# Kernel tuning notes

Hardware: AMD Instinct MI355X
Metric: run time of the kernel (lower is better)

The kernel has to match this reference:

```python
import math
import jax, jax.numpy as jnp
from jax import lax


D_MODEL = 1024
BATCH = 8
SEQ = 4096
DEPTH = 1
DEC_BATCH = 2
DEC_SEQ = 8192

HEAD_DIM = 64
N_ATTN_HEADS = 8
ATTN_WIDTH = N_ATTN_HEADS * HEAD_DIM
ROT_DIM = HEAD_DIM // 4
ROPE_THETA = 500000.0
DILATED_PATTERNS = ((128, 1), (512, 4), (2048, 16))
N_SSM_HEADS = 8
SSM_HEAD_DIM = 64
SSM_WIDTH = N_SSM_HEADS * SSM_HEAD_DIM
SSM_GROUPS = 2
D_STATE = 128
CONV_K = 5
CHUNK = 128
CONV_CH = SSM_WIDTH + 2 * SSM_GROUPS * D_STATE
MIX_WIDTH = ATTN_WIDTH + SSM_WIDTH
IN_SIZES = (ATTN_WIDTH, ATTN_WIDTH, ATTN_WIDTH, SSM_WIDTH, SSM_WIDTH,
            SSM_GROUPS * D_STATE, SSM_GROUPS * D_STATE, N_SSM_HEADS, N_SSM_HEADS)
IN_WIDTH = 3 * ATTN_WIDTH + 2 * SSM_WIDTH + 2 * SSM_GROUPS * D_STATE + 2 * N_SSM_HEADS
N_EXPERTS = 16
CAPACITY_FACTOR = 2
D_FF_EXPERT = 2816
ALPHA = (2.0 * DEPTH) ** 0.25
BETA = (8.0 * DEPTH) ** -0.25
LN_EPS = 1e-5
RMS_EPS = 1e-5


def layer_norm(x, g, b):
    xf = x.astype(jnp.float32)
    mu = jnp.mean(xf, axis=-1, keepdims=True)
    var = jnp.mean(jnp.square(xf - mu), axis=-1, keepdims=True)
    return ((xf - mu) * lax.rsqrt(var + LN_EPS) * g.astype(jnp.float32) + b.astype(jnp.float32)).astype(x.dtype)


def partial_rotary(t, pos):
    half = ROT_DIM // 2
    inv = ROPE_THETA ** (-jnp.arange(half, dtype=jnp.float32) * 2.0 / ROT_DIM)
    ang = pos.astype(jnp.float32)[:, None] * inv[None, :]
    cos = jnp.cos(ang)[None, :, None, :].astype(t.dtype)
    sin = jnp.sin(ang)[None, :, None, :].astype(t.dtype)
    t1 = t[..., :half]
    t2 = t[..., half:ROT_DIM]
    return jnp.concatenate([t1 * cos - t2 * sin, t2 * cos + t1 * sin, t[..., ROT_DIM:]], axis=-1)


def dilated_window_attention(q, k, v, window, dil):
    b, s, h, e = q.shape
    half = window // (2 * dil)
    L = s // dil
    nb = -(-L // half)
    Lp = nb * half

    def to_sub(t):
        t = t.reshape(b, L, dil, h, e).transpose(0, 2, 1, 3, 4)
        t = jnp.pad(t, ((0, 0), (0, 0), (0, Lp - L), (0, 0), (0, 0)))
        return t.reshape(b, dil, nb, half, h, e)

    def band(t):
        tp = jnp.pad(t, ((0, 0), (0, 0), (1, 1), (0, 0), (0, 0), (0, 0)))
        return jnp.concatenate([tp[:, :, :-2], tp[:, :, 1:-1], tp[:, :, 2:]], axis=3)

    qs = to_sub(q)
    kb = band(to_sub(k))
    vb = band(to_sub(v))
    qpos = jnp.arange(nb)[:, None] * half + jnp.arange(half)[None, :]
    kpos = (jnp.arange(nb)[:, None] - 1) * half + jnp.arange(3 * half)[None, :]
    mask = ((jnp.abs(qpos[:, :, None] - kpos[:, None, :]) <= half)
            & (kpos[:, None, :] >= 0) & (kpos[:, None, :] < L))
    scores = jnp.einsum('bdnqhe,bdnkhe->bdnhqk', qs, kb,
                        preferred_element_type=jnp.float32) * (e ** -0.5)
    scores = jnp.where(mask[None, None, :, None], scores, -jnp.inf)
    lse = jax.nn.logsumexp(scores, axis=-1)
    p = jnp.exp(scores - lse[..., None])
    o = jnp.einsum('bdnhqk,bdnkhe->bdnqhe', p, vb.astype(jnp.float32))
    o = o.reshape(b, dil, Lp, h, e)[:, :, :L].transpose(0, 2, 1, 3, 4).reshape(b, s, h, e)
    lse = lse.transpose(0, 1, 2, 4, 3).reshape(b, dil, Lp, h)[:, :, :L]
    lse = lse.transpose(0, 2, 1, 3).reshape(b, s, h)
    return o, lse


def centred_dwconv(u, w, bias):
    out = lax.conv_general_dilated(u, w[:, None, :].astype(u.dtype), window_strides=(1,),
                                   padding=[(CONV_K // 2, CONV_K // 2)],
                                   dimension_numbers=('NWC', 'WIO', 'NWC'),
                                   feature_group_count=u.shape[-1])
    return out + bias.astype(u.dtype)


def ssd_scan(x, dt, A, Bm, Cm):
    b, s, h, p = x.shape
    g = Bm.shape[2]
    r = h // g
    n = Bm.shape[3]
    nc = s // CHUNK
    xc = x.astype(jnp.float32).reshape(b, nc, CHUNK, g, r, p)
    dtc = dt.reshape(b, nc, CHUNK, g, r)
    Bc = Bm.astype(jnp.float32).reshape(b, nc, CHUNK, g, n)
    Cc = Cm.astype(jnp.float32).reshape(b, nc, CHUNK, g, n)
    a_cs = jnp.cumsum(dtc * A.reshape(g, r), axis=2)
    xdt = xc * dtc[..., None]
    diff = a_cs[:, :, :, None] - a_cs[:, :, None, :]
    tri = jnp.tril(jnp.ones((CHUNK, CHUNK), dtype=bool))[:, :, None, None]
    Lm = jnp.exp(jnp.where(tri, diff, -jnp.inf))
    cb = jnp.einsum('bclgn,bcsgn->bclsg', Cc, Bc)
    y_diag = jnp.einsum('bclsgr,bcsgrp->bclgrp', cb[..., None] * Lm, xdt)
    decay_to_end = jnp.exp(a_cs[:, :, -1:] - a_cs)
    states = jnp.einsum('bclgn,bclgr,bclgrp->bcgrpn', Bc, decay_to_end, xdt)
    chunk_decay = jnp.exp(a_cs[:, :, -1])

    def step(prev, inp):
        st, dec = inp
        return prev * dec[..., None, None] + st, prev

    init = jnp.zeros((b, g, r, p, n), jnp.float32)
    _, prev_states = lax.scan(step, init, (states.swapaxes(0, 1), chunk_decay.swapaxes(0, 1)))
    prev_states = prev_states.swapaxes(0, 1)
    y_off = jnp.einsum('bclgn,bcgrpn,bclgr->bclgrp', Cc, prev_states, jnp.exp(a_cs))
    return (y_diag + y_off).reshape(b, s, h, p)


def hybrid_mixer(x, w_in, conv_w, conv_b, dt_bias, a_log, d_skip, ssm_norm_w, w_out):
    b, s, _ = x.shape
    proj = x @ w_in
    cuts = []
    acc = 0
    for sz in IN_SIZES[:-1]:
        acc += sz
        cuts.append(acc)
    q, k, v, z, xs, Bs, Cs, dtf, dtb = jnp.split(proj, cuts, axis=-1)

    pos = jnp.arange(s)
    q = partial_rotary(q.reshape(b, s, N_ATTN_HEADS, HEAD_DIM), pos)
    k = partial_rotary(k.reshape(b, s, N_ATTN_HEADS, HEAD_DIM), pos)
    v = v.reshape(b, s, N_ATTN_HEADS, HEAD_DIM)
    outs = []
    lses = []
    for window, dil in DILATED_PATTERNS:
        o_i, l_i = dilated_window_attention(q, k, v, window, dil)
        outs.append(o_i)
        lses.append(l_i)
    wts = jax.nn.softmax(jnp.stack(lses, axis=0), axis=0)
    attn = jnp.sum(wts[..., None] * jnp.stack(outs, axis=0), axis=0)
    attn = attn.reshape(b, s, ATTN_WIDTH).astype(x.dtype)

    xBC = jax.nn.silu(centred_dwconv(jnp.concatenate([xs, Bs, Cs], axis=-1), conv_w, conv_b))
    xs, Bs, Cs = jnp.split(xBC, [SSM_WIDTH, SSM_WIDTH + SSM_GROUPS * D_STATE], axis=-1)
    xh = xs.reshape(b, s, N_SSM_HEADS, SSM_HEAD_DIM)
    Bg = Bs.reshape(b, s, SSM_GROUPS, D_STATE)
    Cg = Cs.reshape(b, s, SSM_GROUPS, D_STATE)
    dtb32 = dt_bias.astype(jnp.float32)
    dt_f = jax.nn.softplus(dtf.astype(jnp.float32) + dtb32[0])
    dt_b = jax.nn.softplus(dtb.astype(jnp.float32) + dtb32[1])
    A = -jnp.exp(a_log.astype(jnp.float32))
    rev = lambda t: jnp.flip(t, axis=1)
    y_f = ssd_scan(xh, dt_f, A[0], Bg, Cg)
    y_b = rev(ssd_scan(rev(xh), rev(dt_b), A[1], rev(Bg), rev(Cg)))
    y = y_f + y_b + d_skip.astype(jnp.float32)[:, None] * xh.astype(jnp.float32)
    y = y.reshape(b, s, SSM_WIDTH) * jax.nn.silu(z.astype(jnp.float32))
    y = y * lax.rsqrt(jnp.mean(jnp.square(y), axis=-1, keepdims=True) + RMS_EPS) * ssm_norm_w.astype(jnp.float32)

    return jnp.concatenate([attn, y.astype(x.dtype)], axis=-1) @ w_out


def expert_choice_ffn(x, w_router, w_gate, w_up, w_down):
    b, s, d = x.shape
    T = b * s
    cap = CAPACITY_FACTOR * T // N_EXPERTS
    h = x.reshape(T, d)
    aff = jax.nn.softmax((h @ w_router).astype(jnp.float32), axis=-1)
    gate_vals, tok_idx = lax.top_k(aff.T, cap)
    xg = h[tok_idx]
    hid = jax.nn.silu(jnp.einsum('ecd,edf->ecf', xg, w_gate)) * jnp.einsum('ecd,edf->ecf', xg, w_up)
    out = jnp.einsum('ecf,efd->ecd', hid, w_down) * gate_vals[..., None].astype(x.dtype)
    y = jnp.zeros_like(h).at[tok_idx.reshape(-1)].add(out.reshape(-1, d))
    return y.reshape(b, s, d)


def setup_inputs(seed: int = 0) -> dict:
    key = jax.random.key(seed)
    ks = jax.random.split(key, 20)
    f32 = jnp.float32
    x_prompt = jax.random.normal(ks[0], (BATCH, SEQ, D_MODEL), f32)
    x_sample = jax.random.normal(ks[1], (DEC_BATCH, DEC_SEQ, D_MODEL), f32)
    w_in = jax.random.normal(ks[2], (DEPTH, D_MODEL, IN_WIDTH), f32) * D_MODEL ** -0.5
    conv_w = jax.random.normal(ks[3], (DEPTH, CONV_K, CONV_CH), f32) * CONV_K ** -0.5
    conv_b = 0.02 * jax.random.normal(ks[4], (DEPTH, CONV_CH), f32)
    u = jax.random.uniform(ks[5], (DEPTH, 2, N_SSM_HEADS), f32)
    dt0 = jnp.exp(u * (math.log(0.1) - math.log(1e-3)) + math.log(1e-3))
    dt_bias = dt0 + jnp.log(-jnp.expm1(-dt0))
    a_log = jnp.log(jax.random.uniform(ks[6], (DEPTH, 2, N_SSM_HEADS), f32, minval=1.0, maxval=16.0))
    d_skip = 1.0 + 0.1 * jax.random.normal(ks[7], (DEPTH, N_SSM_HEADS), f32)
    ssm_norm_w = 1.0 + 0.1 * jax.random.normal(ks[8], (DEPTH, SSM_WIDTH), f32)
    w_out = jax.random.normal(ks[9], (DEPTH, MIX_WIDTH, D_MODEL), f32) * (MIX_WIDTH ** -0.5) * BETA
    ln1_g = 1.0 + 0.1 * jax.random.normal(ks[10], (DEPTH, D_MODEL), f32)
    ln1_b = 0.02 * jax.random.normal(ks[11], (DEPTH, D_MODEL), f32)
    w_router = jax.random.normal(ks[12], (DEPTH, D_MODEL, N_EXPERTS), f32) * D_MODEL ** -0.5
    w_gate = jax.random.normal(ks[13], (DEPTH, N_EXPERTS, D_MODEL, D_FF_EXPERT), f32) * D_MODEL ** -0.5
    w_up = jax.random.normal(ks[14], (DEPTH, N_EXPERTS, D_MODEL, D_FF_EXPERT), f32) * D_MODEL ** -0.5
    w_down = jax.random.normal(ks[15], (DEPTH, N_EXPERTS, D_FF_EXPERT, D_MODEL), f32) * (D_FF_EXPERT ** -0.5) * BETA
    ln2_g = 1.0 + 0.1 * jax.random.normal(ks[16], (DEPTH, D_MODEL), f32)
    ln2_b = 0.02 * jax.random.normal(ks[17], (DEPTH, D_MODEL), f32)
    return {'x_prompt': x_prompt, 'x_sample': x_sample, 'w_in': w_in, 'conv_w': conv_w,
            'conv_b': conv_b, 'dt_bias': dt_bias, 'a_log': a_log, 'd_skip': d_skip,
            'ssm_norm_w': ssm_norm_w, 'w_out': w_out, 'ln1_g': ln1_g, 'ln1_b': ln1_b,
            'w_router': w_router, 'w_gate': w_gate, 'w_up': w_up, 'w_down': w_down,
            'ln2_g': ln2_g, 'ln2_b': ln2_b}


def reference(x_prompt, x_sample, w_in, conv_w, conv_b, dt_bias, a_log, d_skip, ssm_norm_w,
              w_out, ln1_g, ln1_b, w_router, w_gate, w_up, w_down, ln2_g, ln2_b):
    def trunk(x):
        for l in range(DEPTH):
            mix = hybrid_mixer(x, w_in[l], conv_w[l], conv_b[l], dt_bias[l], a_log[l],
                               d_skip[l], ssm_norm_w[l], w_out[l])
            x = layer_norm(ALPHA * x + mix, ln1_g[l], ln1_b[l])
            ffn = expert_choice_ffn(x, w_router[l], w_gate[l], w_up[l], w_down[l])
            x = layer_norm(ALPHA * x + ffn, ln2_g[l], ln2_b[l])
        return x

    y_prompt = trunk(x_prompt)
    y_sample = trunk(x_sample)
    return (y_prompt, y_sample)
```

## Files before the change

### kernel.hip

```cpp
#include <hip/hip_runtime.h>
#include <hip/hip_cooperative_groups.h>
#include <cstdio>
#include <cstdint>
namespace cg = cooperative_groups;

#define DI __device__ __forceinline__
#define LAS __attribute__((address_space(3)))
typedef unsigned short bf16_t;
typedef short bf16x8 __attribute__((ext_vector_type(8)));
typedef short s16x4 __attribute__((ext_vector_type(4)));
typedef float f32x4 __attribute__((ext_vector_type(4)));
typedef unsigned u32x4 __attribute__((ext_vector_type(4)));
typedef unsigned u32x2 __attribute__((ext_vector_type(2)));
typedef int i32x4 __attribute__((ext_vector_type(4)));
typedef int i32x8 __attribute__((ext_vector_type(8)));

constexpr int TT = 49152;
constexpr int TP = 32768;
constexpr int DM = 1024;
constexpr int INW = 3088;
constexpr int FF = 2816;
constexpr int NE = 16;
constexpr int SLOTS_E = 6144;
constexpr float ALPHA = 1.189207115002721f;
// ... 475 lines not shown
            if (sidx + 1 < 28) { LAS bf16_t* Vw = Vn0 + ((sidx + 1) & 1) * 2304;
#pragma unroll
              for (int i = 0; i < 4; ++i) { const int id = lane + 64 * i; *(LAS u32x4*)(Vw + (id >> 3) * 72 + 8 * (id & 7)) = vb[(u + 1) % 3][i]; } }
            f32x4 sc[2][2];
#pragma unroll
            for (int X = 0; X < 2; ++X)
#pragma unroll
                for (int kt = 0; kt < 2; ++kt) {
                    f32x4 a = {0.f, 0.f, 0.f, 0.f};
                    a = __builtin_amdgcn_mfma_f32_16x16x32_bf16(kb[u][kt][0], qf[X][0], a, 0, 0, 0);
                    a = __builtin_amdgcn_mfma_f32_16x16x32_bf16(kb[u][kt][1], qf[X][1], a, 0, 0, 0);
                    sc[X][kt] = a;
                }
            const int sh = d == 1 ? 0 : (d == 4 ? 2 : 4);
            int rr[2]; unsigned rng[2];
#pragma unroll
            for (int X = 0; X < 2; ++X) {
                const int pq = p0 + 8 * X + 16 * c;
                const int nb = base < 0 ? -base : 0;
                int klo = (pq - win - base) >> sh; const int k2 = (nb + d - 1) >> sh; klo = klo > k2 ? klo : k2;
                int khi = (pq + win - base) >> sh; const int k3 = (S - 1 - base) >> sh; khi = khi < k3 ? khi : k3; khi = khi < nk - 1 ? khi : nk - 1;
                if (!act[X]) { klo = 1 << 20; khi = klo; }
                rr[X] = kbase + 4 * q - klo; rng[X] = (unsigned)(khi - klo);
            }
            bool valid[2][2][4]; float mloc[2];
#pragma unroll
            for (int X = 0; X < 2; ++X) {
                float m = -1e30f;
#pragma unroll
                for (int kt = 0; kt < 2; ++kt)
#pragma unroll
                    for (int j = 0; j < 4; ++j) {
                        valid[X][kt][j] = (unsigned)(rr[X] + 16 * kt + j) <= rng[X];
                        const float sv = valid[X][kt][j] ? sc[X][kt][j] : -1e30f;
                        sc[X][kt][j] = sv; m = fmaxf(m, sv);
                    }
                mloc[X] = m;
            }
#pragma unroll
            for (int X = 0; X < 2; ++X) {
                const u32x2 r = __builtin_amdgcn_permlane32_swap(__float_as_uint(mloc[X]), __float_as_uint(mloc[X]), false, false);
                mloc[X] = fmaxf(fmaxf(mloc[X], __uint_as_float(r[0])), __uint_as_float(r[1]));
            }
#pragma unroll
            for (int X = 0; X < 2; ++X) {
                const u32x2 r = __builtin_amdgcn_permlane16_swap(__float_as_uint(mloc[X]), __float_as_uint(mloc[X]), false, false);
                mloc[X] = fmaxf(fmaxf(mloc[X], __uint_as_float(r[0])), __uint_as_float(r[1]));
            }
            float alpha[2]; bf16x8 pf[2];
#pragma unroll
            for (int X = 0; X < 2; ++X) {
                const float mnew = fmaxf(mrun[X], mloc[X]); alpha[X] = __builtin_amdgcn_exp2f(mrun[X] - mnew); mrun[X] = mnew;
                float ps = 0.f; float pv[2][4];
#pragma unroll
                for (int kt = 0; kt < 2; ++kt)
#pragma unroll
                    for (int j = 0; j < 4; ++j) { pv[kt][j] = valid[X][kt][j] ? __builtin_amdgcn_exp2f(sc[X][kt][j] - mnew) : 0.f; ps += pv[kt][j]; }
                lsum[X] = lsum[X] * alpha[X] + ps;
                u32x4 pw; pw.x = pk2(pv[0][0], pv[0][1]); pw.y = pk2(pv[0][2], pv[0][3]); pw.z = pk2(pv[1][0], pv[1][1]); pw.w = pk2(pv[1][2], pv[1][3]);
                pf[X] = __builtin_bit_cast(bf16x8, pw);
            }
#pragma unroll
            for (int d4 = 0; d4 < 4; ++d4)
#pragma unroll
                for (int X = 0; X < 2; ++X) O[X][d4] = __builtin_amdgcn_mfma_f32_16x16x32_bf16(vf[d4], pf[X], O[X][d4] * alpha[X], 0, 0, 0);
            }
          }
        }
#undef ATT_LOADS
#pragma unroll
        for (int X = 0; X < 2; ++X) {
            float l = lsum[X]; l += __shfl_xor(l, 16); l += __shfl_xor(l, 32);
            const float inv = 1.0f / l;
            bf16_t* orow = mix + (size_t)(t0 + 8 * X + 16 * c) * DM + head * 64 + 4 * q;
#pragma unroll
            for (int d4 = 0; d4 < 4; ++d4) { u32x2 w; w.x = pk2(O[X][d4][0] * inv, O[X][d4][1] * inv); w.y = pk2(O[X][d4][2] * inv, O[X][d4][3] * inv); *(u32x2*)(orow + 16 * d4) = w; }
        }
    }
}

constexpr size_t WS_SLOC = WS_P;
constexpr size_t WS_DEC = WS_P + 96 * MiB;
constexpr int N_SSD_ITEMS = 6144;
struct SsdItem { int h, dir, g, tb, ts; float A; };
DI SsdItem ssd_decode(const Params& p, int it) {
    int w, ci; if (it < 4096) { w = it >> 5; ci = it & 31; } else { w = 128 + ((it - 4096) >> 6); ci = (it - 4096) & 63; }
    SsdItem I; const int seq = w >> 4; I.h = (w >> 1) & 7; I.dir = w & 1; I.g = I.h >> 2;
    const int S = seq < 8 ? 4096 : 8192, sbase = seq < 8 ? seq * 4096 : TP + (seq - 8) * 8192;
    I.tb = I.dir ? sbase + S - 1 - 128 * ci : sbase + 128 * ci; I.ts = I.dir ? -1 : 1;
    I.A = -__expf(p.in[6][I.dir * 8 + I.h]);
    return I;
}
#define SSD_TOK(I, l) ((I).tb + (I).ts * (l))
DI void ssd_scan_chunk(float d0, float d1, float A, LAS float* acs, LAS float* dts, int lane) {
    const float v0 = d0 * A, v1 = d1 * A; float ps = v0 + v1;
#pragma unroll
    for (int o = 1; o < 64; o <<= 1) { const float t = __shfl_up(ps, o); if (lane >= o) ps += t; }
    acs[2 * lane] = ps - v1; acs[2 * lane + 1] = ps; dts[2 * lane] = d0; dts[2 * lane + 1] = d1;
}
DI void st_tr8(LAS bf16_t* wp, int stride, const u32x4 v) {
    wp[0 * stride] = (bf16_t)(v.x & 0xffffu); wp[1 * stride] = (bf16_t)(v.x >> 16); wp[2 * stride] = (bf16_t)(v.y & 0xffffu); wp[3 * stride] = (bf16_t)(v.y >> 16);
    wp[4 * stride] = (bf16_t)(v.z & 0xffffu); wp[5 * stride] = (bf16_t)(v.z >> 16); wp[6 * stride] = (bf16_t)(v.w & 0xffffu); wp[7 * stride] = (bf16_t)(v.w >> 16);
}
DI void ssd_state_phase(const Params& p, LAS unsigned char* lds, int wave, int lane) {
    const int tid = TIDX(wave), c = lane & 15, q = lane >> 4, w = wave, qp = (lane & 15) >> 2, pp = lane & 3;
    LAS float* acs = (LAS float*)(lds + 0); LAS float* dts = (LAS float*)(lds + 512);
    LAS bf16_t* Xt2 = (LAS bf16_t*)(lds + 1024); LAS bf16_t* Bt = (LAS bf16_t*)(lds + 1024 + 128 * 144);
    const float* dtb = (const float*)(p.ws + WS_DT);
    const bf16_t* XCb = (const bf16_t*)(p.ws + WS_XC);
    bf16_t* Sl = (bf16_t*)(p.ws + WS_SLOC); float* decv = (float*)(p.ws + WS_DEC);
    int it = (gridDim.x % 8 == 0) ? ((int)blockIdx.x % 8) * ((int)gridDim.x / 8) + (int)blockIdx.x / 8 : (int)blockIdx.x;
    if (it >= N_SSD_ITEMS) return;
    SsdItem I = ssd_decode(p, it);
    float pd0 = 0.f, pd1 = 0.f; u32x4 xv[2], bv[4];
#define SSD_LOADS_A(I) do { \
        if (w == 0) { pd0 = dtb[(size_t)SSD_TOK(I, 2 * lane) * 16 + (I).dir * 8 + (I).h]; pd1 = dtb[(size_t)SSD_TOK(I, 2 * lane + 1) * 16 + (I).dir * 8 + (I).h]; } \
        _Pragma("unroll") for (int i = 0; i < 2; ++i) { const int id = tid + NTHR * i, l = id >> 3, pc = id & 7; \
            xv[i] = *(const u32x4*)(XCb + (size_t)((I).h >> 2) * TILE_ELEMS + (size_t)SSD_TOK(I, l) * 256 + ((I).h & 3) * 64 + 8 * pc); } \
        _Pragma("unroll") for (int i = 0; i < 4; ++i) { const int id = tid + NTHR * i, l = id >> 4, ncn = id & 15; \
            bv[i] = *(const u32x4*)(XCb + 2 * TILE_ELEMS + (size_t)SSD_TOK(I, l) * 256 + (I).g * 128 + 8 * ncn); } } while (0)
    SSD_LOADS_A(I);
    for (; it < N_SSD_ITEMS; it += gridDim.x) {
        if (w == 0) ssd_scan_chunk(pd0, pd1, I.A, acs, dts, lane);
        __syncthreads();
        const float aend = acs[127];
#pragma unroll
        for (int i = 0; i < 2; ++i) {
            const int id = tid + NTHR * i, l = id >> 3, pc = id & 7;
            const float s2 = dts[l] * __expf(aend - acs[l]);
            const u32x4 v = xv[i];
            u32x4 o; o.x = pk2(bflo(v.x) * s2, bfhi(v.x) * s2); o.y = pk2(bflo(v.y) * s2, bfhi(v.y) * s2); o.z = pk2(bflo(v.z) * s2, bfhi(v.z) * s2); o.w = pk2(bflo(v.w) * s2, bfhi(v.w) * s2);
            *(LAS u32x4*)(Xt2 + l * 72 + 8 * pc) = o;
        }
#pragma unroll
        for (int i = 0; i < 4; ++i) { const int id = tid + NTHR * i; *(LAS u32x4*)(Bt + (id >> 4) * 136 + 8 * (id & 15)) = bv[i]; }
        const int itn = it + gridDim.x;
        if (itn < N_SSD_ITEMS) { I = ssd_decode(p, itn); SSD_LOADS_A(I); }
        __syncthreads();
        bf16_t* so = Sl + (size_t)it * 8192 + 16 * w + 4 * q;
#pragma unroll
        for (int pt = 0; pt < 4; ++pt) {
            f32x4 a = {0.f, 0.f, 0.f, 0.f};
#pragma unroll
            for (int ks = 0; ks < 4; ++ks) {
                const LAS bf16_t* br = Bt + (32 * ks + 8 * q + qp) * 136 + 16 * w + 4 * pp;
                const LAS bf16_t* xr = Xt2 + (32 * ks + 8 * q + qp) * 72 + 16 * pt + 4 * pp;
                const bf16x8 bfr = tr_pair(br, br + 4 * 136), xf = tr_pair(xr, xr + 4 * 72);
                a = __builtin_amdgcn_mfma_f32_16x16x32_bf16(bfr, xf, a, 0, 0, 0);
            }
            u32x2 o; o.x = pk2(a[0], a[1]); o.y = pk2(a[2], a[3]);
            *(u32x2*)(so + (16 * pt + c) * 128) = o;
        }
        if (tid == 0) decv[it] = __expf(aend);
    }
#undef SSD_LOADS_A
}
DI void ssd_scan_phase(const Params& p, int wave) {
    unsigned* Sl = (unsigned*)(p.ws + WS_SLOC); const float* decv = (const float*)(p.ws + WS_DEC);
    for (int chain = blockIdx.x * NTHR + TIDX(wave); chain < 160 * 4096; chain += gridDim.x * NTHR) {
        const int w = chain >> 12, j = chain & 4095;
        const int nc = w < 128 ? 32 : 64, cb = w < 128 ? 32 * w : 4096 + 64 * (w - 128);
        unsigned* ptr = Sl + (size_t)cb * 4096 + j; const float* dp = decv + cb;
        float s0 = 0.f, s1 = 0.f;
        for (int c0 = 0; c0 < nc; c0 += 8) {
            unsigned v[8]; float d[8];
#pragma unroll
            for (int k = 0; k < 8; ++k) { v[k] = ptr[(size_t)(c0 + k) * 4096]; d[k] = dp[c0 + k]; }
#pragma unroll
            for (int k = 0; k < 8; ++k) { ptr[(size_t)(c0 + k) * 4096] = pk2(s0, s1); s0 = s0 * d[k] + bflo(v[k]); s1 = s1 * d[k] + bfhi(v[k]); }
        }
    }
}
constexpr int SSDC_ACS = 0  , SSDC_XT1 = 2048, SSDC_BN = SSDC_XT1 + 128 * 144, SSDC_SBF = SSDC_BN + 128 * 272, SSDC_END = SSDC_SBF + 64 * 272;
static_assert(SSDC_END <= 131072, "ssd lds");
DI void ssd_out_phase(const Params& p, LAS unsigned char* lds, int wave, int lane) {
    const int tid = TIDX(wave), c = lane & 15, q = lane >> 4, w = wave, qp = (lane & 15) >> 2, pp = lane & 3;
    LAS bf16_t* Xt1 = (LAS bf16_t*)(lds + SSDC_XT1); LAS bf16_t* Bn = (LAS bf16_t*)(lds + SSDC_BN); LAS bf16_t* Sbf = (LAS bf16_t*)(lds + SSDC_SBF);
    const float* dtb = (const float*)(p.ws + WS_DT);
    const bf16_t* XCb = (const bf16_t*)(p.ws + WS_XC);
    const bf16_t* Sl = (const bf16_t*)(p.ws + WS_SLOC);
    int it = (gridDim.x % 8 == 0) ? ((int)blockIdx.x % 8) * ((int)gridDim.x / 8) + (int)blockIdx.x / 8 : (int)blockIdx.x;
    if (it >= N_SSD_ITEMS) return;
    SsdItem I = ssd_decode(p, it);
    float pd0 = 0.f, pd1 = 0.f; u32x4 xv[2], bv[4], sv[2]; bf16x8 Cn[4];
#define SSD_LOADS_C(I, itx) do { \
        if (w == 0) { pd0 = dtb[(size_t)SSD_TOK(I, 2 * lane) * 16 + (I).dir * 8 + (I).h]; pd1 = dtb[(size_t)SSD_TOK(I, 2 * lane + 1) * 16 + (I).dir * 8 + (I).h]; } \
        _Pragma("unroll") for (int i = 0; i < 2; ++i) { const int id = tid + NTHR * i, l = id >> 3, pc = id & 7; \
            xv[i] = *(const u32x4*)(XCb + (size_t)((I).h >> 2) * TILE_ELEMS + (size_t)SSD_TOK(I, l) * 256 + ((I).h & 3) * 64 + 8 * pc); \
            sv[i] = *(const u32x4*)(Sl + (size_t)(itx) * 8192 + (size_t)id * 8); } \
        _Pragma("unroll") for (int i = 0; i < 4; ++i) { const int id = tid + NTHR * i, l = id >> 4, ncn = id & 15; \
            bv[i] = *(const u32x4*)(XCb + 2 * TILE_ELEMS + (size_t)SSD_TOK(I, l) * 256 + (I).g * 128 + 8 * ncn); } \
        { const bf16_t* cr = XCb + 3 * TILE_ELEMS + (size_t)SSD_TOK(I, 16 * w + c) * 256 + (I).g * 128 + 8 * q; \
          _Pragma("unroll") for (int ks = 0; ks < 4; ++ks) Cn[ks] = *(const bf16x8*)(cr + 32 * ks); } } while (0)
    SSD_LOADS_C(I, it);
    int par = 0;
    for (; it < N_SSD_ITEMS; it += gridDim.x, par ^= 1) {
        LAS float* acs = (LAS float*)(lds + SSDC_ACS + par * 1024); LAS float* dts = acs + 128;
        if (w == 0) ssd_scan_chunk(pd0, pd1, I.A, acs, dts, lane);
        __syncthreads();
#pragma unroll
        for (int i = 0; i < 2; ++i) {
            const int id = tid + NTHR * i, l = id >> 3, pc = id & 7;
            const float s1 = dts[l];
            const u32x4 v = xv[i];
            u32x4 o; o.x = pk2(bflo(v.x) * s1, bfhi(v.x) * s1); o.y = pk2(bflo(v.y) * s1, bfhi(v.y) * s1); o.z = pk2(bflo(v.z) * s1, bfhi(v.z) * s1); o.w = pk2(bflo(v.w) * s1, bfhi(v.w) * s1);
            *(LAS u32x4*)(Xt1 + l * 72 + 8 * pc) = o;
            *(LAS u32x4*)(Sbf + (id >> 4) * 136 + 8 * (id & 15)) = sv[i];
        }
#pragma unroll
        for (int i = 0; i < 4; ++i) { const int id = tid + NTHR * i; *(LAS u32x4*)(Bn + (id >> 4) * 136 + 8 * (id & 15)) = bv[i]; }
        bf16x8 Cf[4];
#pragma unroll
        for (int ks = 0; ks < 4; ++ks) Cf[ks] = Cn[ks];
        const SsdItem Ic = I;
        const int itn = it + gridDim.x;
        if (itn < N_SSD_ITEMS) { I = ssd_decode(p, itn); SSD_LOADS_C(I, itn); }
        __syncthreads();
        {
            const int l = 16 * w + c;
            const float al = acs[l];
            f32x4 acc[4];
#pragma unroll
            for (int pt = 0; pt < 4; ++pt) {
                f32x4 a = {0.f, 0.f, 0.f, 0.f};
#pragma unroll
                for (int ks = 0; ks < 4; ++ks) { const bf16x8 sf = *(const LAS bf16x8*)(Sbf + (16 * pt + c) * 136 + 32 * ks + 8 * q); a = __builtin_amdgcn_mfma_f32_16x16x32_bf16(sf, Cf[ks], a, 0, 0, 0); }
                acc[pt] = a * __expf(al);
            }
            const int nsp = (w >> 1) + 1;
            for (int sp = 0; sp < nsp; ++sp) {
                f32x4 M[2];
#pragma unroll
                for (int hh = 0; hh < 2; ++hh) {
                    const int st = 2 * sp + hh;
                    f32x4 G = {0.f, 0.f, 0.f, 0.f};
                    if (st <= w) {
#pragma unroll
                        for (int ks = 0; ks < 4; ++ks) { const bf16x8 bfr = *(const LAS bf16x8*)(Bn + (16 * st + c) * 136 + 32 * ks + 8 * q); G = __builtin_amdgcn_mfma_f32_16x16x32_bf16(bfr, Cf[ks], G, 0, 0, 0); }
#pragma unroll
                        for (int j = 0; j < 4; ++j) { const int s = 16 * st + 4 * q + j; const float e = __expf(al - acs[s]); G[j] = (s <= l) ? G[j] * e : 0.f; }
                    }
                    M[hh] = G;
                }
                u32x4 pw; pw.x = pk2(M[0][0], M[0][1]); pw.y = pk2(M[0][2], M[0][3]); pw.z = pk2(M[1][0], M[1][1]); pw.w = pk2(M[1][2], M[1][3]);
                const bf16x8 pf = __builtin_bit_cast(bf16x8, pw);
#pragma unroll
                for (int pt = 0; pt < 4; ++pt) {
                    const LAS bf16_t* xr = Xt1 + (32 * sp + 4 * q + qp) * 72 + 16 * pt + 4 * pp;
                    const bf16x8 xf = tr_pair(xr, xr + 16 * 72);
                    acc[pt] = __builtin_amdgcn_mfma_f32_16x16x32_bf16(xf, pf, acc[pt], 0, 0, 0);
                }
            }
            bf16_t* yr = (bf16_t*)(p.ws + (Ic.dir ? WS_YB : WS_YF)) + Ic.h * 64 + (size_t)SSD_TOK(Ic, l) * 512 + 4 * q;
#pragma unroll
            for (int pt = 0; pt < 4; ++pt) { u32x2 o; o.x = pk2(acc[pt][0], acc[pt][1]); o.y = pk2(acc[pt][2], acc[pt][3]); *(u32x2*)(yr + 16 * pt) = o; }
        }
    }
#undef SSD_LOADS_C
}

DI void gate_phase(const Params& p, int gw, int NGW, int lane) {
    const bf16_t* yf = (const bf16_t*)(p.ws + WS_YF); const bf16_t* yb = (const bf16_t*)(p.ws + WS_YB);
    const bf16_t* xh = (const bf16_t*)(p.ws + WS_XC) + (size_t)(lane >> 5) * TILE_ELEMS + (8 * lane & 255);
    const bf16_t* zt = (const bf16_t*)(p.ws + WS_P) + (size_t)(6 + (lane >> 5)) * TILE_ELEMS + (8 * lane & 255);
    bf16_t* mix = (bf16_t*)(p.ws + WS_MIX) + 512 + 8 * lane;
    const float D = p.in[7][lane >> 3];
    float nw[8];
#pragma unroll
    for (int e = 0; e < 8; ++e) nw[e] = p.in[8][8 * lane + e];
    for (int t = gw; t < TT; t += NGW) {
        const u32x4 a = *(const u32x4*)(yf + (size_t)t * 512 + 8 * lane), b = *(const u32x4*)(yb + (size_t)t * 512 + 8 * lane);
        const u32x4 x = *(const u32x4*)(xh + (size_t)t * 256), z = *(const u32x4*)(zt + (size_t)t * 256);
        float y[8];
        y[0] = (bflo(a.x) + bflo(b.x) + D * bflo(x.x)) * silu_f(bflo(z.x)); y[1] = (bfhi(a.x) + bfhi(b.x) + D * bfhi(x.x)) * silu_f(bfhi(z.x));
        y[2] = (bflo(a.y) + bflo(b.y) + D * bflo(x.y)) * silu_f(bflo(z.y)); y[3] = (bfhi(a.y) + bfhi(b.y) + D * bfhi(x.y)) * silu_f(bfhi(z.y));
        y[4] = (bflo(a.z) + bflo(b.z) + D * bflo(x.z)) * silu_f(bflo(z.z)); y[5] = (bfhi(a.z) + bfhi(b.z) + D * bfhi(x.z)) * silu_f(bfhi(z.z));
        y[6] = (bflo(a.w) + bflo(b.w) + D * bflo(x.w)) * silu_f(bflo(z.w)); y[7] = (bfhi(a.w) + bfhi(b.w) + D * bfhi(x.w)) * silu_f(bfhi(z.w));
        float ss = 0.f;
#pragma unroll
        for (int e = 0; e < 8; ++e) ss += y[e] * y[e];
        ss = wave_sum(ss);
        const float r = 1.0f / sqrtf(ss * (1.0f / 512.0f) + RMS_EPS);
        u32x4 o; o.x = pk2(y[0] * r * nw[0], y[1] * r * nw[1]); o.y = pk2(y[2] * r * nw[2], y[3] * r * nw[3]); o.z = pk2(y[4] * r * nw[4], y[5] * r * nw[5]); o.w = pk2(y[6] * r * nw[6], y[7] * r * nw[7]);
        *(u32x4*)(mix + (size_t)t * DM) = o;
    }
}

DI void expert_gu_weights_phase(const Params& p, LAS unsigned char* lds, int gw, int NGW, int wave, int lane) {
    LAS float* scr = (LAS float*)(lds + wave * 16384);
    for (int it = gw; it < 16 * 2816; it += NGW) {
        const int e = it / 2816, r = it % 2816;
        const int isup = r >= 1408, rr = isup ? r - 1408 : r, kb = rr / 88, nb = rr % 88, n0 = 32 * nb;
        const float* W = (isup ? p.in[14] : p.in[13]) + (size_t)e * DM * FF;
        transpose_item_f8(W, FF, 64 * kb, n0, p.ws + WS_WGU, DM, e * 5632 + 256 * (n0 >> 7) + (n0 & 127) + (isup ? 128 : 0), WGU_SCALE, scr, lane);
    }
}
DI void expert_down_weights(const Params& p, LAS unsigned char* lds, int vw, int NVW, int wave, int lane) {
    LAS float* scr = (LAS float*)(lds + 4096 + wave * 16384);
    for (int it = vw; it < 16 * 1408; it += NVW) {
        const int e = it / 1408, rr = it % 1408, kb = rr / 32, nb = rr % 32;
        transpose_item_f8(p.in[15] + (size_t)e * FF * DM, DM, 64 * kb, 32 * nb, p.ws + WS_WD, FF, e * 1024 + 32 * nb, WD_SCALE, scr, lane);
    }
}

DI void ln1_router_phase(const Params& p, LAS unsigned char* lds, int gw, int NGW, int wave, int lane) {
    const int tid = TIDX(wave);
    LAS float* wT = (LAS float*)lds;
    for (int id = tid; id < 16384; id += NTHR) { const int k = id >> 4, e = id & 15; wT[e * 1024 + k] = p.in[12][id]; }
    __syncthreads();
    f32x4 gg[4], bb[4];
#pragma unroll
    for (int j = 0; j < 4; ++j) { gg[j] = ((const f32x4*)p.in[10])[64 * j + lane]; bb[j] = ((const f32x4*)p.in[11])[64 * j + lane]; }
    unsigned char* x1b = p.ws + WS_X1B; float* aff = (float*)(p.ws + WS_AFF);
    for (int t = gw; t < TT; t += NGW) {
        f32x4* orow = (f32x4*)(p.out + (size_t)t * DM) + lane;
        f32x4 v[4]; float s = 0.f;
#pragma unroll
        for (int j = 0; j < 4; ++j) { v[j] = orow[64 * j]; s += (v[j][0] + v[j][1]) + (v[j][2] + v[j][3]); }
        const float mean = wave_sum(s) * (1.0f / DM); float s2 = 0.f;
#pragma unroll
        for (int j = 0; j < 4; ++j) { v[j] = v[j] - mean; s2 += (v[j][0] * v[j][0] + v[j][1] * v[j][1]) + (v[j][2] * v[j][2] + v[j][3] * v[j][3]); }
        const float rstd = 1.0f / sqrtf(wave_sum(s2) * (1.0f / DM) + LN_EPS);
        unsigned* o4 = (unsigned*)(x1b + (size_t)t * DM) + lane;
#pragma unroll
        for (int j = 0; j < 4; ++j) {
            v[j] = v[j] * rstd * gg[j] + bb[j];
            orow[64 * j] = v[j] * ALPHA;
            o4[64 * j] = pk4_f8(v[j][0], v[j][1], v[j][2], v[j][3]);
        }
        float r[16]; dot16(v, wT, lane, r);
        float mx = r[0];
#pragma unroll
        for (int e = 1; e < 16; ++e) mx = fmaxf(mx, r[e]);
        float den = 0.f, mine = 0.f;
#pragma unroll
        for (int e = 0; e < 16; ++e) { const float ex = __expf(r[e] - mx); den += ex; mine = (lane == e) ? ex : mine; }
        if (lane < 16) aff[(size_t)lane * TT + t] = mine / den;
    }
// ... 253 lines not shown
```

Baseline: 2.466 ms.

## Process forward and backward SSD scan directions together per chunk

Each work unit now covers one 128-token chunk for one head in both scan directions, instead of separate items per direction. The X, B and C tiles are loaded once and shared by the forward and reversed computations. The backward cumulative sums come from a downward shuffle scan over the same chunk in natural token order. This roughly halves global loads of the shared operands and cuts the item count, at the cost of more registers and LDS per block, and the intra-chunk G product is now computed for all sub-tiles rather than only the causal ones.

```diff
diff --git a/kernel.hip b/kernel.hip
--- a/kernel.hip
+++ b/kernel.hip
@@ -581,76 +581,77 @@
 constexpr size_t WS_SLOC = WS_P;
 constexpr size_t WS_DEC = WS_P + 96 * MiB;
 constexpr int N_SSD_ITEMS = 6144;
-struct SsdItem { int h, dir, g, tb, ts; float A; };
-DI SsdItem ssd_decode(const Params& p, int it) {
-    int w, ci; if (it < 4096) { w = it >> 5; ci = it & 31; } else { w = 128 + ((it - 4096) >> 6); ci = (it - 4096) & 63; }
-    SsdItem I; const int seq = w >> 4; I.h = (w >> 1) & 7; I.dir = w & 1; I.g = I.h >> 2;
-    const int S = seq < 8 ? 4096 : 8192, sbase = seq < 8 ? seq * 4096 : TP + (seq - 8) * 8192;
-    I.tb = I.dir ? sbase + S - 1 - 128 * ci : sbase + 128 * ci; I.ts = I.dir ? -1 : 1;
-    I.A = -__expf(p.in[6][I.dir * 8 + I.h]);
+constexpr int N_SSD_UNITS = 3072;
+struct SsdUnit { int h, g, tok0, itf, itb; float Af, Ab; };
+DI SsdUnit ssd_decode(const Params& p, int u) {
+    SsdUnit I; const int cg = u >> 3; I.h = u & 7; I.g = I.h >> 2; I.tok0 = cg * 128;
+    int seq, cn, nc; if (cg < 256) { seq = cg >> 5; cn = cg & 31; nc = 32; } else { seq = 8 + ((cg - 256) >> 6); cn = (cg - 256) & 63; nc = 64; }
+    const int wf = seq * 16 + I.h * 2, wb = wf + 1;
+    I.itf = (wf < 128 ? 32 * wf : 4096 + 64 * (wf - 128)) + cn;
+    I.itb = (wb < 128 ? 32 * wb : 4096 + 64 * (wb - 128)) + (nc - 1 - cn);
+    I.Af = -__expf(p.in[6][I.h]); I.Ab = -__expf(p.in[6][8 + I.h]);
     return I;
 }
-#define SSD_TOK(I, l) ((I).tb + (I).ts * (l))
-DI void ssd_scan_chunk(float d0, float d1, float A, LAS float* acs, LAS float* dts, int lane) {
-    const float v0 = d0 * A, v1 = d1 * A; float ps = v0 + v1;
-#pragma unroll
-    for (int o = 1; o < 64; o <<= 1) { const float t = __shfl_up(ps, o); if (lane >= o) ps += t; }
-    acs[2 * lane] = ps - v1; acs[2 * lane + 1] = ps; dts[2 * lane] = d0; dts[2 * lane + 1] = d1;
-}
-DI void st_tr8(LAS bf16_t* wp, int stride, const u32x4 v) {
-    wp[0 * stride] = (bf16_t)(v.x & 0xffffu); wp[1 * stride] = (bf16_t)(v.x >> 16); wp[2 * stride] = (bf16_t)(v.y & 0xffffu); wp[3 * stride] = (bf16_t)(v.y >> 16);
-    wp[4 * stride] = (bf16_t)(v.z & 0xffffu); wp[5 * stride] = (bf16_t)(v.z >> 16); wp[6 * stride] = (bf16_t)(v.w & 0xffffu); wp[7 * stride] = (bf16_t)(v.w >> 16);
-}
+DI void ssd_scan_chunk2(float f0, float f1, float b0, float b1, float Af, float Ab, LAS float* acsf, LAS float* acsb, LAS float* dtsf, LAS float* dtsb, int lane) {
+    const float v0 = f0 * Af, v1 = f1 * Af; float ps = v0 + v1;
+    const float w0 = b0 * Ab, w1 = b1 * Ab; float qs = w0 + w1;
+#pragma unroll
+    for (int o = 1; o < 64; o <<= 1) { const float t = __shfl_up(ps, o); const float t2 = __shfl_down(qs, o); if (lane >= o) ps += t; if (lane + o < 64) qs += t2; }
+    acsf[2 * lane] = ps - v1; acsf[2 * lane + 1] = ps; acsb[2 * lane] = qs; acsb[2 * lane + 1] = qs - w0;
+    dtsf[2 * lane] = f0; dtsf[2 * lane + 1] = f1; dtsb[2 * lane] = b0; dtsb[2 * lane + 1] = b1;
+}
+DI u32x4 scale8(const u32x4 v, float sc) { u32x4 o; o.x = pk2(bflo(v.x) * sc, bfhi(v.x) * sc); o.y = pk2(bflo(v.y) * sc, bfhi(v.y) * sc); o.z = pk2(bflo(v.z) * sc, bfhi(v.z) * sc); o.w = pk2(bflo(v.w) * sc, bfhi(v.w) * sc); return o; }
 DI void ssd_state_phase(const Params& p, LAS unsigned char* lds, int wave, int lane) {
     const int tid = TIDX(wave), c = lane & 15, q = lane >> 4, w = wave, qp = (lane & 15) >> 2, pp = lane & 3;
-    LAS float* acs = (LAS float*)(lds + 0); LAS float* dts = (LAS float*)(lds + 512);
-    LAS bf16_t* Xt2 = (LAS bf16_t*)(lds + 1024); LAS bf16_t* Bt = (LAS bf16_t*)(lds + 1024 + 128 * 144);
+    LAS float* acsf = (LAS float*)(lds + 0); LAS float* acsb = (LAS float*)(lds + 512); LAS float* dtsf = (LAS float*)(lds + 1024); LAS float* dtsb = (LAS float*)(lds + 1536);
+    LAS bf16_t* Xf = (LAS bf16_t*)(lds + 2048); LAS bf16_t* Xb = (LAS bf16_t*)(lds + 2048 + 18432); LAS bf16_t* Bn = (LAS bf16_t*)(lds + 2048 + 2 * 18432);
     const float* dtb = (const float*)(p.ws + WS_DT);
     const bf16_t* XCb = (const bf16_t*)(p.ws + WS_XC);
     bf16_t* Sl = (bf16_t*)(p.ws + WS_SLOC); float* decv = (float*)(p.ws + WS_DEC);
     int it = (gridDim.x % 8 == 0) ? ((int)blockIdx.x % 8) * ((int)gridDim.x / 8) + (int)blockIdx.x / 8 : (int)blockIdx.x;
-    if (it >= N_SSD_ITEMS) return;
-    SsdItem I = ssd_decode(p, it);
-    float pd0 = 0.f, pd1 = 0.f; u32x4 xv[2], bv[4];
+    if (it >= N_SSD_UNITS) return;
+    SsdUnit I = ssd_decode(p, it);
+    float pf0 = 0.f, pf1 = 0.f, pb0 = 0.f, pb1 = 0.f; u32x4 xv[2], bv[4];
 #define SSD_LOADS_A(I) do { \
-        if (w == 0) { pd0 = dtb[(size_t)SSD_TOK(I, 2 * lane) * 16 + (I).dir * 8 + (I).h]; pd1 = dtb[(size_t)SSD_TOK(I, 2 * lane + 1) * 16 + (I).dir * 8 + (I).h]; } \
+        if (w == 0) { const float* d_ = dtb + (size_t)((I).tok0 + 2 * lane) * 16 + (I).h; pf0 = d_[0]; pb0 = d_[8]; pf1 = d_[16]; pb1 = d_[24]; } \
         _Pragma("unroll") for (int i = 0; i < 2; ++i) { const int id = tid + NTHR * i, l = id >> 3, pc = id & 7; \
-            xv[i] = *(const u32x4*)(XCb + (size_t)((I).h >> 2) * TILE_ELEMS + (size_t)SSD_TOK(I, l) * 256 + ((I).h & 3) * 64 + 8 * pc); } \
+            xv[i] = *(const u32x4*)(XCb + (size_t)((I).h >> 2) * TILE_ELEMS + (size_t)((I).tok0 + l) * 256 + ((I).h & 3) * 64 + 8 * pc); } \
         _Pragma("unroll") for (int i = 0; i < 4; ++i) { const int id = tid + NTHR * i, l = id >> 4, ncn = id & 15; \
-            bv[i] = *(const u32x4*)(XCb + 2 * TILE_ELEMS + (size_t)SSD_TOK(I, l) * 256 + (I).g * 128 + 8 * ncn); } } while (0)
+            bv[i] = *(const u32x4*)(XCb + 2 * TILE_ELEMS + (size_t)((I).tok0 + l) * 256 + (I).g * 128 + 8 * ncn); } } while (0)
     SSD_LOADS_A(I);
-    for (; it < N_SSD_ITEMS; it += gridDim.x) {
-        if (w == 0) ssd_scan_chunk(pd0, pd1, I.A, acs, dts, lane);
+    for (; it < N_SSD_UNITS; it += gridDim.x) {
+        if (w == 0) ssd_scan_chunk2(pf0, pf1, pb0, pb1, I.Af, I.Ab, acsf, acsb, dtsf, dtsb, lane);
         __syncthreads();
-        const float aend = acs[127];
+        const float aendf = acsf[127], aendb = acsb[0];
 #pragma unroll
         for (int i = 0; i < 2; ++i) {
             const int id = tid + NTHR * i, l = id >> 3, pc = id & 7;
-            const float s2 = dts[l] * __expf(aend - acs[l]);
-            const u32x4 v = xv[i];
-            u32x4 o; o.x = pk2(bflo(v.x) * s2, bfhi(v.x) * s2); o.y = pk2(bflo(v.y) * s2, bfhi(v.y) * s2); o.z = pk2(bflo(v.z) * s2, bfhi(v.z) * s2); o.w = pk2(bflo(v.w) * s2, bfhi(v.w) * s2);
-            *(LAS u32x4*)(Xt2 + l * 72 + 8 * pc) = o;
-        }
-#pragma unroll
-        for (int i = 0; i < 4; ++i) { const int id = tid + NTHR * i; *(LAS u32x4*)(Bt + (id >> 4) * 136 + 8 * (id & 15)) = bv[i]; }
+            *(LAS u32x4*)(Xf + l * 72 + 8 * pc) = scale8(xv[i], dtsf[l] * __expf(aendf - acsf[l]));
+            *(LAS u32x4*)(Xb + l * 72 + 8 * pc) = scale8(xv[i], dtsb[l] * __expf(aendb - acsb[l]));
+        }
+#pragma unroll
+        for (int i = 0; i < 4; ++i) { const int id = tid + NTHR * i; *(LAS u32x4*)(Bn + (id >> 4) * 136 + 8 * (id & 15)) = bv[i]; }
+        const int itf = I.itf, itb = I.itb;
         const int itn = it + gridDim.x;
-        if (itn < N_SSD_ITEMS) { I = ssd_decode(p, itn); SSD_LOADS_A(I); }
+        if (itn < N_SSD_UNITS) { I = ssd_decode(p, itn); SSD_LOADS_A(I); }
         __syncthreads();
-        bf16_t* so = Sl + (size_t)it * 8192 + 16 * w + 4 * q;
+        bf16_t* sof = Sl + (size_t)itf * 8192 + 16 * w + 4 * q; bf16_t* sob = Sl + (size_t)itb * 8192 + 16 * w + 4 * q;
 #pragma unroll
         for (int pt = 0; pt < 4; ++pt) {
-            f32x4 a = {0.f, 0.f, 0.f, 0.f};
+            f32x4 af = {0.f, 0.f, 0.f, 0.f}, ab = {0.f, 0.f, 0.f, 0.f};
 #pragma unroll
             for (int ks = 0; ks < 4; ++ks) {
-                const LAS bf16_t* br = Bt + (32 * ks + 8 * q + qp) * 136 + 16 * w + 4 * pp;
-                const LAS bf16_t* xr = Xt2 + (32 * ks + 8 * q + qp) * 72 + 16 * pt + 4 * pp;
-                const bf16x8 bfr = tr_pair(br, br + 4 * 136), xf = tr_pair(xr, xr + 4 * 72);
-                a = __builtin_amdgcn_mfma_f32_16x16x32_bf16(bfr, xf, a, 0, 0, 0);
-            }
-            u32x2 o; o.x = pk2(a[0], a[1]); o.y = pk2(a[2], a[3]);
-            *(u32x2*)(so + (16 * pt + c) * 128) = o;
-        }
-        if (tid == 0) decv[it] = __expf(aend);
+                const LAS bf16_t* br = Bn + (32 * ks + 8 * q + qp) * 136 + 16 * w + 4 * pp;
+                const LAS bf16_t* xrf = Xf + (32 * ks + 8 * q + qp) * 72 + 16 * pt + 4 * pp;
+                const LAS bf16_t* xrb = Xb + (32 * ks + 8 * q + qp) * 72 + 16 * pt + 4 * pp;
+                const bf16x8 bfr = tr_pair(br, br + 4 * 136);
+                af = __builtin_amdgcn_mfma_f32_16x16x32_bf16(bfr, tr_pair(xrf, xrf + 4 * 72), af, 0, 0, 0);
+                ab = __builtin_amdgcn_mfma_f32_16x16x32_bf16(bfr, tr_pair(xrb, xrb + 4 * 72), ab, 0, 0, 0);
+            }
+            u32x2 o; o.x = pk2(af[0], af[1]); o.y = pk2(af[2], af[3]); *(u32x2*)(sof + (16 * pt + c) * 128) = o;
+            o.x = pk2(ab[0], ab[1]); o.y = pk2(ab[2], ab[3]); *(u32x2*)(sob + (16 * pt + c) * 128) = o;
+        }
+        if (tid == 0) { decv[itf] = __expf(aendf); decv[itb] = __expf(aendb); }
     }
 #undef SSD_LOADS_A
 }
@@ -670,89 +671,103 @@
         }
     }
 }
-constexpr int SSDC_ACS = 0  , SSDC_XT1 = 2048, SSDC_BN = SSDC_XT1 + 128 * 144, SSDC_SBF = SSDC_BN + 128 * 272, SSDC_END = SSDC_SBF + 64 * 272;
+constexpr int SSDC_XF = 4096, SSDC_XB = SSDC_XF + 18432, SSDC_BN = SSDC_XB + 18432, SSDC_SF = SSDC_BN + 128 * 272, SSDC_SB = SSDC_SF + 64 * 272, SSDC_END = SSDC_SB + 64 * 272;
 static_assert(SSDC_END <= 131072, "ssd lds");
 DI void ssd_out_phase(const Params& p, LAS unsigned char* lds, int wave, int lane) {
     const int tid = TIDX(wave), c = lane & 15, q = lane >> 4, w = wave, qp = (lane & 15) >> 2, pp = lane & 3;
-    LAS bf16_t* Xt1 = (LAS bf16_t*)(lds + SSDC_XT1); LAS bf16_t* Bn = (LAS bf16_t*)(lds + SSDC_BN); LAS bf16_t* Sbf = (LAS bf16_t*)(lds + SSDC_SBF);
+    LAS bf16_t* Xf = (LAS bf16_t*)(lds + SSDC_XF); LAS bf16_t* Xb = (LAS bf16_t*)(lds + SSDC_XB); LAS bf16_t* Bn = (LAS bf16_t*)(lds + SSDC_BN);
+    LAS bf16_t* Sf = (LAS bf16_t*)(lds + SSDC_SF); LAS bf16_t* Sb = (LAS bf16_t*)(lds + SSDC_SB);
     const float* dtb = (const float*)(p.ws + WS_DT);
     const bf16_t* XCb = (const bf16_t*)(p.ws + WS_XC);
     const bf16_t* Sl = (const bf16_t*)(p.ws + WS_SLOC);
     int it = (gridDim.x % 8 == 0) ? ((int)blockIdx.x % 8) * ((int)gridDim.x / 8) + (int)blockIdx.x / 8 : (int)blockIdx.x;
-    if (it >= N_SSD_ITEMS) return;
-    SsdItem I = ssd_decode(p, it);
-    float pd0 = 0.f, pd1 = 0.f; u32x4 xv[2], bv[4], sv[2]; bf16x8 Cn[4];
-#define SSD_LOADS_C(I, itx) do { \
-        if (w == 0) { pd0 = dtb[(size_t)SSD_TOK(I, 2 * lane) * 16 + (I).dir * 8 + (I).h]; pd1 = dtb[(size_t)SSD_TOK(I, 2 * lane + 1) * 16 + (I).dir * 8 + (I).h]; } \
+    if (it >= N_SSD_UNITS) return;
+    SsdUnit I = ssd_decode(p, it);
+    float pf0 = 0.f, pf1 = 0.f, pb0 = 0.f, pb1 = 0.f; u32x4 xv[2], bv[4], svf[2], svb[2]; bf16x8 Cn[4];
+#define SSD_LOADS_C(I) do { \
+        if (w == 0) { const float* d_ = dtb + (size_t)((I).tok0 + 2 * lane) * 16 + (I).h; pf0 = d_[0]; pb0 = d_[8]; pf1 = d_[16]; pb1 = d_[24]; } \
         _Pragma("unroll") for (int i = 0; i < 2; ++i) { const int id = tid + NTHR * i, l = id >> 3, pc = id & 7; \
-            xv[i] = *(const u32x4*)(XCb + (size_t)((I).h >> 2) * TILE_ELEMS + (size_t)SSD_TOK(I, l) * 256 + ((I).h & 3) * 64 + 8 * pc); \
-            sv[i] = *(const u32x4*)(Sl + (size_t)(itx) * 8192 + (size_t)id * 8); } \
+            xv[i] = *(const u32x4*)(XCb + (size_t)((I).h >> 2) * TILE_ELEMS + (size_t)((I).tok0 + l) * 256 + ((I).h & 3) * 64 + 8 * pc); \
+            svf[i] = *(const u32x4*)(Sl + (size_t)(I).itf * 8192 + (size_t)id * 8); svb[i] = *(const u32x4*)(Sl + (size_t)(I).itb * 8192 + (size_t)id * 8); } \
         _Pragma("unroll") for (int i = 0; i < 4; ++i) { const int id = tid + NTHR * i, l = id >> 4, ncn = id & 15; \
-            bv[i] = *(const u32x4*)(XCb + 2 * TILE_ELEMS + (size_t)SSD_TOK(I, l) * 256 + (I).g * 128 + 8 * ncn); } \
-        { const bf16_t* cr = XCb + 3 * TILE_ELEMS + (size_t)SSD_TOK(I, 16 * w + c) * 256 + (I).g * 128 + 8 * q; \
+            bv[i] = *(const u32x4*)(XCb + 2 * TILE_ELEMS + (size_t)((I).tok0 + l) * 256 + (I).g * 128 + 8 * ncn); } \
+        { const bf16_t* cr = XCb + 3 * TILE_ELEMS + (size_t)((I).tok0 + 16 * w + c) * 256 + (I).g * 128 + 8 * q; \
           _Pragma("unroll") for (int ks = 0; ks < 4; ++ks) Cn[ks] = *(const bf16x8*)(cr + 32 * ks); } } while (0)
-    SSD_LOADS_C(I, it);
+    SSD_LOADS_C(I);
     int par = 0;
-    for (; it < N_SSD_ITEMS; it += gridDim.x, par ^= 1) {
-        LAS float* acs = (LAS float*)(lds + SSDC_ACS + par * 1024); LAS float* dts = acs + 128;
-        if (w == 0) ssd_scan_chunk(pd0, pd1, I.A, acs, dts, lane);
+    for (; it < N_SSD_UNITS; it += gridDim.x, par ^= 1) {
+        LAS float* acsf = (LAS float*)(lds + par * 2048); LAS float* acsb = acsf + 128; LAS float* dtsf = acsf + 256; LAS float* dtsb = acsf + 384;
+        if (w == 0) ssd_scan_chunk2(pf0, pf1, pb0, pb1, I.Af, I.Ab, acsf, acsb, dtsf, dtsb, lane);
         __syncthreads();
 #pragma unroll
         for (int i = 0; i < 2; ++i) {
             const int id = tid + NTHR * i, l = id >> 3, pc = id & 7;
-            const float s1 = dts[l];
-            const u32x4 v = xv[i];
-            u32x4 o; o.x = pk2(bflo(v.x) * s1, bfhi(v.x) * s1); o.y = pk2(bflo(v.y) * s1, bfhi(v.y) * s1); o.z = pk2(bflo(v.z) * s1, bfhi(v.z) * s1); o.w = pk2(bflo(v.w) * s1, bfhi(v.w) * s1);
-            *(LAS u32x4*)(Xt1 + l * 72 + 8 * pc) = o;
-            *(LAS u32x4*)(Sbf + (id >> 4) * 136 + 8 * (id & 15)) = sv[i];
+            *(LAS u32x4*)(Xf + l * 72 + 8 * pc) = scale8(xv[i], dtsf[l]);
+            *(LAS u32x4*)(Xb + l * 72 + 8 * pc) = scale8(xv[i], dtsb[l]);
+            *(LAS u32x4*)(Sf + (id >> 4) * 136 + 8 * (id & 15)) = svf[i];
+            *(LAS u32x4*)(Sb + (id >> 4) * 136 + 8 * (id & 15)) = svb[i];
         }
 #pragma unroll
         for (int i = 0; i < 4; ++i) { const int id = tid + NTHR * i; *(LAS u32x4*)(Bn + (id >> 4) * 136 + 8 * (id & 15)) = bv[i]; }
         bf16x8 Cf[4];
 #pragma unroll
         for (int ks = 0; ks < 4; ++ks) Cf[ks] = Cn[ks];
-        const SsdItem Ic = I;
+        const int tok0 = I.tok0, hh = I.h;
         const int itn = it + gridDim.x;
-        if (itn < N_SSD_ITEMS) { I = ssd_decode(p, itn); SSD_LOADS_C(I, itn); }
+        if (itn < N_SSD_UNITS) { I = ssd_decode(p, itn); SSD_LOADS_C(I); }
         __syncthreads();
         {
             const int l = 16 * w + c;
-            const float al = acs[l];
-            f32x4 acc[4];
+            const float alf = acsf[l], alb = acsb[l];
+            f32x4 accf[4], accb[4];
 #pragma unroll
             for (int pt = 0; pt < 4; ++pt) {
-                f32x4 a = {0.f, 0.f, 0.f, 0.f};
-#pragma unroll
-                for (int ks = 0; ks < 4; ++ks) { const bf16x8 sf = *(const LAS bf16x8*)(Sbf + (16 * pt + c) * 136 + 32 * ks + 8 * q); a = __builtin_amdgcn_mfma_f32_16x16x32_bf16(sf, Cf[ks], a, 0, 0, 0); }
-                acc[pt] = a * __expf(al);
-            }
-            const int nsp = (w >> 1) + 1;
-            for (int sp = 0; sp < nsp; ++sp) {
-                f32x4 M[2];
-#pragma unroll
-                for (int hh = 0; hh < 2; ++hh) {
-                    const int st = 2 * sp + hh;
+                f32x4 a = {0.f, 0.f, 0.f, 0.f}, b = {0.f, 0.f, 0.f, 0.f};
+#pragma unroll
+                for (int ks = 0; ks < 4; ++ks) {
+                    a = __builtin_amdgcn_mfma_f32_16x16x32_bf16(*(const LAS bf16x8*)(Sf + (16 * pt + c) * 136 + 32 * ks + 8 * q), Cf[ks], a, 0, 0, 0);
+                    b = __builtin_amdgcn_mfma_f32_16x16x32_bf16(*(const LAS bf16x8*)(Sb + (16 * pt + c) * 136 + 32 * ks + 8 * q), Cf[ks], b, 0, 0, 0);
+                }
+                accf[pt] = a * __expf(alf); accb[pt] = b * __expf(alb);
+            }
+            const int spd = w >> 1;
+            for (int sp = 0; sp < 4; ++sp) {
+                f32x4 Mf[2], Mb[2];
+#pragma unroll
+                for (int hx = 0; hx < 2; ++hx) {
+                    const int st = 2 * sp + hx;
                     f32x4 G = {0.f, 0.f, 0.f, 0.f};
-                    if (st <= w) {
-#pragma unroll
-                        for (int ks = 0; ks < 4; ++ks) { const bf16x8 bfr = *(const LAS bf16x8*)(Bn + (16 * st + c) * 136 + 32 * ks + 8 * q); G = __builtin_amdgcn_mfma_f32_16x16x32_bf16(bfr, Cf[ks], G, 0, 0, 0); }
-#pragma unroll
-                        for (int j = 0; j < 4; ++j) { const int s = 16 * st + 4 * q + j; const float e = __expf(al - acs[s]); G[j] = (s <= l) ? G[j] * e : 0.f; }
+#pragma unroll
+                    for (int ks = 0; ks < 4; ++ks) G = __builtin_amdgcn_mfma_f32_16x16x32_bf16(*(const LAS bf16x8*)(Bn + (16 * st + c) * 136 + 32 * ks + 8 * q), Cf[ks], G, 0, 0, 0);
+#pragma unroll
+                    for (int j = 0; j < 4; ++j) {
+                        const int sx = 16 * st + 4 * q + j;
+                        Mf[hx][j] = (sx <= l) ? G[j] * __expf(alf - acsf[sx]) : 0.f;
+                        Mb[hx][j] = (sx >= l) ? G[j] * __expf(alb - acsb[sx]) : 0.f;
                     }
-                    M[hh] = G;
                 }
-                u32x4 pw; pw.x = pk2(M[0][0], M[0][1]); pw.y = pk2(M[0][2], M[0][3]); pw.z = pk2(M[1][0], M[1][1]); pw.w = pk2(M[1][2], M[1][3]);
-                const bf16x8 pf = __builtin_bit_cast(bf16x8, pw);
-#pragma unroll
-                for (int pt = 0; pt < 4; ++pt) {
-                    const LAS bf16_t* xr = Xt1 + (32 * sp + 4 * q + qp) * 72 + 16 * pt + 4 * pp;
-                    const bf16x8 xf = tr_pair(xr, xr + 16 * 72);
-                    acc[pt] = __builtin_amdgcn_mfma_f32_16x16x32_bf16(xf, pf, acc[pt], 0, 0, 0);
+                if (sp <= spd) {
+                    u32x4 pw; pw.x = pk2(Mf[0][0], Mf[0][1]); pw.y = pk2(Mf[0][2], Mf[0][3]); pw.z = pk2(Mf[1][0], Mf[1][1]); pw.w = pk2(Mf[1][2], Mf[1][3]);
+                    const bf16x8 pf = __builtin_bit_cast(bf16x8, pw);
+#pragma unroll
+                    for (int pt = 0; pt < 4; ++pt) { const LAS bf16_t* xr = Xf + (32 * sp + 4 * q + qp) * 72 + 16 * pt + 4 * pp;
+                        accf[pt] = __builtin_amdgcn_mfma_f32_16x16x32_bf16(tr_pair(xr, xr + 16 * 72), pf, accf[pt], 0, 0, 0); }
                 }
-            }
-            bf16_t* yr = (bf16_t*)(p.ws + (Ic.dir ? WS_YB : WS_YF)) + Ic.h * 64 + (size_t)SSD_TOK(Ic, l) * 512 + 4 * q;
-#pragma unroll
-            for (int pt = 0; pt < 4; ++pt) { u32x2 o; o.x = pk2(acc[pt][0], acc[pt][1]); o.y = pk2(acc[pt][2], acc[pt][3]); *(u32x2*)(yr + 16 * pt) = o; }
+                if (sp >= spd) {
+                    u32x4 pw; pw.x = pk2(Mb[0][0], Mb[0][1]); pw.y = pk2(Mb[0][2], Mb[0][3]); pw.z = pk2(Mb[1][0], Mb[1][1]); pw.w = pk2(Mb[1][2], Mb[1][3]);
+                    const bf16x8 pf = __builtin_bit_cast(bf16x8, pw);
+#pragma unroll
+                    for (int pt = 0; pt < 4; ++pt) { const LAS bf16_t* xr = Xb + (32 * sp + 4 * q + qp) * 72 + 16 * pt + 4 * pp;
+                        accb[pt] = __builtin_amdgcn_mfma_f32_16x16x32_bf16(tr_pair(xr, xr + 16 * 72), pf, accb[pt], 0, 0, 0); }
+                }
+            }
+            bf16_t* yrf = (bf16_t*)(p.ws + WS_YF) + hh * 64 + (size_t)(tok0 + l) * 512 + 4 * q;
+            bf16_t* yrb = (bf16_t*)(p.ws + WS_YB) + hh * 64 + (size_t)(tok0 + l) * 512 + 4 * q;
+#pragma unroll
+            for (int pt = 0; pt < 4; ++pt) {
+                u32x2 o; o.x = pk2(accf[pt][0], accf[pt][1]); o.y = pk2(accf[pt][2], accf[pt][3]); *(u32x2*)(yrf + 16 * pt) = o;
+                o.x = pk2(accb[pt][0], accb[pt][1]); o.y = pk2(accb[pt][2], accb[pt][3]); *(u32x2*)(yrb + 16 * pt) = o;
+            }
         }
     }
 #undef SSD_LOADS_C
```

Measured after the change: 2.454 ms. About the same (-0.5%).
